# Kernel tuning notes

Measured on AMD Instinct MI355X. Metric: run time of the kernel, lower is better.

Reference implementation:

```python
import jax
import jax.numpy as jnp
from jax import lax

D_MODEL = 1024
BATCH = 4
SEQ = 8192
DEPTH = 2

CTX_LEN = 256
GRID_W = 64
N_BRANCH = 3
BRANCH_W = 512
MLA_HEADS = 8
MLA_NOPE = 64
MLA_ROPE = 32
MLA_QK = MLA_NOPE + MLA_ROPE
MLA_V = BRANCH_W // MLA_HEADS
MLA_Q_LORA = 256
MLA_KV_LORA = 128
GLA_HEADS = 4
GLA_DK = (D_MODEL // 2) // GLA_HEADS
GLA_DV = BRANCH_W // GLA_HEADS
GLA_GATE_RANK = 16
GLA_GATE_NORMALIZER = 16.0
RET_HEADS = 4
RET_DK = BRANCH_W // RET_HEADS
RET_DV = BRANCH_W // RET_HEADS
D_FF = 2816
CONV_W = 3
CHUNK = 64
Q_BLOCK = 128
ROPE_THETA = 10000.0
RET_THETA = 10000.0
EPS = 1e-6
F32 = jnp.float32

IN_LAYOUT = (
    ('mla_q', MLA_Q_LORA),
    ('mla_kv', MLA_KV_LORA),
    ('mla_kr', MLA_ROPE),
    ('gla_q', GLA_HEADS * GLA_DK),
    ('gla_k', GLA_HEADS * GLA_DK),
    ('gla_v', GLA_HEADS * GLA_DV),
    ('gla_g', GLA_HEADS * GLA_DV),
    ('gla_rf', GLA_GATE_RANK),
    ('gla_rb', GLA_GATE_RANK),
    ('ret_q', RET_HEADS * RET_DK),
    ('ret_k', RET_HEADS * RET_DK),
    ('ret_v', RET_HEADS * RET_DV),
    ('ret_g', RET_HEADS * RET_DV),
    ('gate_mla', D_MODEL),
    ('gate_gla', D_MODEL),
    ('gate_ret', D_MODEL),
)
N_IN = sum(width for _, width in IN_LAYOUT)
CTX_SIDE = ('mla_kv', 'mla_kr', 'gla_k', 'gla_v', 'gla_rf', 'gla_rb', 'ret_k', 'ret_v')
QUERY_SIDE = ('mla_q', 'gla_q', 'gla_g', 'ret_q', 'ret_g', 'gate_mla', 'gate_gla', 'gate_ret')


def rms_norm(x, w=None):
    x32 = x.astype(F32)
    y = x32 * lax.rsqrt(jnp.mean(x32 * x32, axis=-1, keepdims=True) + EPS)
    if w is not None:
        y = y * w.astype(F32)
    return y.astype(x.dtype)


def modulate(x, shift, scale):
    return x * (1 + scale) + shift


def split_heads(t, n_heads):
    b, s, _ = t.shape
    return t.reshape(b, s, n_heads, -1).transpose(0, 2, 1, 3)


def merge_heads(t):
    b, h, s, d = t.shape
    return t.transpose(0, 2, 1, 3).reshape(b, s, h * d)


def in_proj(a, w, names):
    out, start = {}, 0
    for name, width in IN_LAYOUT:
        if name in names:
            out[name] = a @ w[:, start:start + width]
        start += width
    return out


def rope_tables(pos, dim, theta):
    inv = theta ** (-jnp.arange(dim // 2, dtype=F32) * 2.0 / dim)
    ang = pos.astype(F32)[:, None] * inv[None, :]
    return jnp.cos(ang), jnp.sin(ang)


def retention_tables(pos):
    inv = 1.0 / (RET_THETA ** jnp.linspace(0.0, 1.0, RET_DK // 2, dtype=F32))
    ang = pos.astype(F32)[:, None] * inv[None, :]
    return jnp.cos(ang), jnp.sin(ang)


def rotate_half(x, cos, sin):
    n = x.shape[-1] // 2
    x1, x2 = x[..., :n], x[..., n:]
    return jnp.concatenate([x1 * cos - x2 * sin, x1 * sin + x2 * cos], axis=-1).astype(x.dtype)


def axial_rope(x, tabs):
    cos_r, sin_r, cos_c, sin_c = tabs
    half = x.shape[-1] // 2
    return jnp.concatenate([rotate_half(x[..., :half], cos_r, sin_r),
                            rotate_half(x[..., half:], cos_c, sin_c)], axis=-1)


def mla_rope(t, tabs):
    if tabs is None:
        return t
    return jnp.concatenate([t[..., :MLA_NOPE], axial_rope(t[..., MLA_NOPE:], tabs)], axis=-1)


def mla_queries(cq, q_norm_a, w_qb, q_norm, tabs):
    q = split_heads(rms_norm(cq, q_norm_a) @ w_qb, MLA_HEADS)
    return mla_rope(rms_norm(q, q_norm), tabs)


def mla_keys_values(ckv, kr, kv_norm_a, w_kvb, k_norm, tabs):
    kv = split_heads(rms_norm(ckv, kv_norm_a) @ w_kvb, MLA_HEADS)
    b, h, t, _ = kv.shape
    k_rope = jnp.broadcast_to(kr[:, None], (b, h, t, MLA_ROPE))
    k = rms_norm(jnp.concatenate([kv[..., :MLA_NOPE], k_rope], axis=-1), k_norm)
    return mla_rope(k, tabs), kv[..., MLA_NOPE:]


def attend(q, k, v):
    s = jnp.einsum('bhqd,bhkd->bhqk', q, k, preferred_element_type=F32) * (MLA_QK ** -0.5)
    p = jax.nn.softmax(s, axis=-1).astype(v.dtype)
    return jnp.einsum('bhqk,bhkd->bhqd', p, v)


def blocked_attend(q, k, v):
    b, h, s, d = q.shape
    qb = jnp.moveaxis(q.reshape(b, h, s // Q_BLOCK, Q_BLOCK, d), 2, 0)
    ob = lax.map(lambda qi: attend(qi, k, v), qb)
    return jnp.moveaxis(ob, 0, 2).reshape(b, h, s, v.shape[-1])


def chunk_mask(inclusive):
    idx = jnp.arange(CHUNK)
    return idx[:, None] >= idx[None, :] if inclusive else idx[:, None] > idx[None, :]


def gla_chunk_scan(q, k, v, log_a, s0, inclusive):
    b_, h, t, dk = k.shape
    dv = v.shape[-1]
    n = t // CHUNK
    kc = k.reshape(b_, h, n, CHUNK, dk).astype(F32)
    vc = v.reshape(b_, h, n, CHUNK, dv).astype(F32)
    cum = jnp.cumsum(log_a.reshape(b_, h, n, CHUNK, dk).astype(F32), axis=3)
    cum_last = cum[:, :, :, -1]
    inc = jnp.einsum('bhnjd,bhnjv->bhndv', kc * jnp.exp(cum_last[:, :, :, None] - cum), vc)

    def step(s, xs):
        decay, u = xs
        return decay[..., None] * s + u, s

    s_final, s_start = lax.scan(step, s0, (jnp.moveaxis(jnp.exp(cum_last), 2, 0), jnp.moveaxis(inc, 2, 0)))
    if q is None:
        return None, s_final
    s_start = jnp.moveaxis(s_start, 0, 2)
    q_dec = q.reshape(b_, h, n, CHUNK, dk).astype(F32) * jnp.exp(cum)
    att = jnp.einsum('bhnid,bhnjd->bhnij', q_dec, kc * jnp.exp(-cum))
    att = jnp.where(chunk_mask(inclusive), att, 0.0)
    o = jnp.einsum('bhnij,bhnjv->bhniv', att, vc) + jnp.einsum('bhnid,bhndv->bhniv', q_dec, s_start)
    return o.reshape(b_, h, t, dv).astype(v.dtype), s_final


def ret_chunk_scan(q, k, v, log_g, s0, inclusive):
    b_, h, t, dk = k.shape
    dv = v.shape[-1]
    n = t // CHUNK
    idx = jnp.arange(CHUNK, dtype=F32)
    lg = log_g.astype(F32)
    kc = k.reshape(b_, h, n, CHUNK, dk).astype(F32)
    vc = v.reshape(b_, h, n, CHUNK, dv).astype(F32)
    zeta = jnp.exp((CHUNK - 1 - idx)[None, :] * lg[:, None])
    inc = jnp.einsum('bhnjd,bhnjv->bhndv', kc * zeta[None, :, None, :, None], vc)
    g_chunk = jnp.exp(CHUNK * lg)[None, :, None, None]

    def step(s, u):
        return g_chunk * s + u, s

    s_final, s_start = lax.scan(step, s0, jnp.moveaxis(inc, 2, 0))
    if q is None:
        return None, s_final
    s_start = jnp.moveaxis(s_start, 0, 2)
    mask = chunk_mask(inclusive)
    rel = jnp.where(mask, idx[:, None] - idx[None, :], 0.0)
    dmat = jnp.where(mask[None], jnp.exp(rel[None] * lg[:, None, None]), 0.0)
    xi = jnp.exp((idx + 1.0)[None, :] * lg[:, None])
    qc = q.reshape(b_, h, n, CHUNK, dk).astype(F32)
    att = jnp.einsum('bhnid,bhnjd->bhnij', qc, kc) * dmat[None, :, None]
    o = (jnp.einsum('bhnij,bhnjv->bhniv', att, vc)
         + jnp.einsum('bhnid,bhndv->bhniv', qc, s_start) * xi[None, :, None, :, None])
    return o.reshape(b_, h, t, dv).astype(v.dtype), s_final


def scan_both_directions(chunk_fn, q, k, v, dec_f, dec_b, s_f, s_b, per_token_decay):
    rev = lambda t: None if t is None else jnp.flip(t, axis=2)
    o_f, s_f = chunk_fn(q, k, v, dec_f, s_f, True)
    o_b, s_b = chunk_fn(rev(q), rev(k), rev(v), rev(dec_b) if per_token_decay else dec_b, s_b, False)
    o = None if q is None else o_f + rev(o_b)
    return o, s_f, s_b


def gla_log_decay(r, w2, b):
    return jax.nn.log_sigmoid((r @ w2 + b).astype(F32)) / GLA_GATE_NORMALIZER


def gated_head_norm(o, g, w):
    return merge_heads(rms_norm(o, w)).astype(g.dtype) * jax.nn.silu(g)


def gated_merge(ys, gs, b_gate, w_branch, w_out):
    out = None
    for n in range(N_BRANCH):
        term = jax.nn.sigmoid(gs[n] + b_gate[n]) * (ys[n] @ w_branch[n])
        out = term if out is None else out + term
    return out @ w_out


def token_mixers(a, ac, need_ctx, lat_tabs, ret_lat_tabs, ret_ctx_tabs, w_in, b_gate,
                 mla_q_norm_a, mla_w_qb, mla_kv_norm_a, mla_w_kvb, mla_q_norm, mla_k_norm,
                 gla_w_gk2, gla_b_gk, gla_o_norm, ret_decay, w_branch, w_out):
    bsz = a.shape[0]
    p = in_proj(a, w_in, CTX_SIDE + QUERY_SIDE)
    pc = in_proj(ac, w_in, CTX_SIDE + QUERY_SIDE if need_ctx else CTX_SIDE)

    k_c, v_c = mla_keys_values(pc['mla_kv'], pc['mla_kr'], mla_kv_norm_a, mla_w_kvb, mla_k_norm, None)
    k_l, v_l = mla_keys_values(p['mla_kv'], p['mla_kr'], mla_kv_norm_a, mla_w_kvb, mla_k_norm, lat_tabs)
    q_l = mla_queries(p['mla_q'], mla_q_norm_a, mla_w_qb, mla_q_norm, lat_tabs)
    y_mla = merge_heads(blocked_attend(q_l, jnp.concatenate([k_c, k_l], axis=2),
                                       jnp.concatenate([v_c, v_l], axis=2)))

    def gla_inputs(z, with_q):
        q = split_heads(z['gla_q'], GLA_HEADS) * (GLA_DK ** -0.5) if with_q else None
        k = split_heads(z['gla_k'], GLA_HEADS)
        v = split_heads(z['gla_v'], GLA_HEADS)
        la_f = split_heads(gla_log_decay(z['gla_rf'], gla_w_gk2[0], gla_b_gk[0]), GLA_HEADS)
        la_b = split_heads(gla_log_decay(z['gla_rb'], gla_w_gk2[1], gla_b_gk[1]), GLA_HEADS)
        return q, k, v, la_f, la_b

    zg = jnp.zeros((bsz, GLA_HEADS, GLA_DK, GLA_DV), F32)
    o_gc, sg_f, sg_b = scan_both_directions(gla_chunk_scan, *gla_inputs(pc, need_ctx), zg, zg, True)
    o_gl, _, _ = scan_both_directions(gla_chunk_scan, *gla_inputs(p, True), sg_f, sg_b, True)
    y_gla = gated_head_norm(o_gl, p['gla_g'], gla_o_norm)

    log_g = -jnp.exp(ret_decay.astype(F32))

    def ret_inputs(z, tabs, with_q):
        q = rotate_half(split_heads(z['ret_q'], RET_HEADS), *tabs) if with_q else None
        k = rotate_half(split_heads(z['ret_k'], RET_HEADS), *tabs) * (RET_DK ** -0.5)
        v = split_heads(z['ret_v'], RET_HEADS)
        return q, k, v

    zr = jnp.zeros((bsz, RET_HEADS, RET_DK, RET_DV), F32)
    o_rc, sr_f, sr_b = scan_both_directions(ret_chunk_scan, *ret_inputs(pc, ret_ctx_tabs, need_ctx),
                                            log_g[0], log_g[1], zr, zr, False)
    o_rl, _, _ = scan_both_directions(ret_chunk_scan, *ret_inputs(p, ret_lat_tabs, True),
                                      log_g[0], log_g[1], sr_f, sr_b, False)
    y_ret = gated_head_norm(o_rl, p['ret_g'], None)

    y = gated_merge((y_mla, y_gla, y_ret), (p['gate_mla'], p['gate_gla'], p['gate_ret']),
                    b_gate, w_branch, w_out)
    if not need_ctx:
        return y, None
    q_c = mla_queries(pc['mla_q'], mla_q_norm_a, mla_w_qb, mla_q_norm, None)
    y_c = gated_merge((merge_heads(attend(q_c, k_c, v_c)),
                       gated_head_norm(o_gc, pc['gla_g'], gla_o_norm),
                       gated_head_norm(o_rc, pc['ret_g'], None)),
                      (pc['gate_mla'], pc['gate_gla'], pc['gate_ret']), b_gate, w_branch, w_out)
    return y, y_c

# ... rest of the reference not shown
```

## Files before the change

### kernel.hip

```cpp
#include <hip/hip_runtime.h>
#include <hip/hip_bf16.h>
#include <hip/hip_cooperative_groups.h>
#include <cstdio>
#include <cstdint>
namespace cg = cooperative_groups;
#define DI __device__ __forceinline__
#define LAS __attribute__((address_space(3)))
namespace pg8 {
#define PG8_LAS __attribute__((address_space(3)))
typedef unsigned short bf16_t;
typedef short bf16x8 __attribute__((ext_vector_type(8)));
typedef float f32x4 __attribute__((ext_vector_type(4)));
typedef unsigned u32x4 __attribute__((ext_vector_type(4)));
constexpr int BM = 256, BK = 64, HALF = 128, HTB = HALF * BK * 2  , STAGE_BYTES = 8 * HTB, NXCD = 8, WGM = 8;

__host__ __device__ __forceinline__ int lds_byte(int r, int c) { const int st = (r >> 4) * 2 + (c >> 5), rr = r & 15, cc = c & 31, ob = rr * 64 + cc * 2; return st * 1024 + (ob ^ (((ob >> 9) & 1) << 5)); }
__host__ __device__ __forceinline__ void stage_rc(int b, int& R, int& C) { const int st = b / 1024, sb = b % 1024, swz = sb ^ (((sb >> 9) & 1) << 5); R = (st >> 1) * 16 + swz / 64; C = (st & 1) * 32 + (swz % 64) / 2; }
__host__ __device__ __forceinline__ int perm32(int rho) { const int n = rho >> 4, i = rho & 15; return 8 * (i >> 2) + 4 * n + (i & 3); }

struct Unit { int pm, pn; };
struct Gemm { const bf16_t* A; const bf16_t* Bt; int M, N, K, lda; };

struct StaticOrder {
    int nM, nN, nwg, G, c;
    __host__ __device__ void init(int M, int N, int G_, int c_) { nM = M / BM; nN = N / BM; nwg = nM * nN; G = G_; c = c_; }
    __host__ __device__ bool next(int i, Unit& u) const {
        const long L = (long)i * G + c; if (L >= nwg) return false;
        int wgid = (int)L; { const int q = nwg / NXCD, r = nwg % NXCD, xcd = wgid % NXCD, off = wgid / NXCD; wgid = (xcd < r ? xcd * (q + 1) : r * (q + 1) + (xcd - r) * q) + off; }
        const int nig = WGM * nN, gid = wgid / nig, fm = gid * WGM, gsz = (nM - fm) < WGM ? (nM - fm) : WGM;
        u.pm = fm + ((wgid % nig) % gsz); u.pn = (wgid % nig) / gsz; return true;
    }
    __device__ __forceinline__ void a_ready(const Unit&) const {}
    __device__ __forceinline__ void done(const Unit&) const {}
};

__device__ __forceinline__ unsigned cvt_pk_bf16(float lo, float hi) { unsigned r; asm volatile("v_cvt_pk_bf16_f32 %0, %1, %2" : "=v"(r) : "v"(lo), "v"(hi)); return r; }
template <class Epi, class Sched, bool ALIGN_EPI = false, bool SP2 = false>
__device__ __forceinline__ void gemm_phase(PG8_LAS unsigned char* lds, const Gemm g, const Sched& S, const Epi& E) {
    const int tid = threadIdx.x, wid = __builtin_amdgcn_readfirstlane(tid >> 6), lane = tid & 63, wr = wid >> 2, wc = wid & 3, fr = lane & 15, fq = lane >> 4;
    const int K = g.K, nt = K / BK;
    unsigned voffA[2], voffB[2];
#pragma unroll
    for (int i = 0; i < 2; ++i) { int R, C; stage_rc(tid * 16 + i * 8192, R, C); const int Rb = Epi::PERM ? ((R & ~31) + perm32(R & 31)) : R;
        voffA[i] = (unsigned)(R * g.lda + C) * 2u; voffB[i] = (unsigned)(Rb * K + C) * 2u; }
    const size_t kstep = (size_t)(BK * 2);
    const size_t hstep = (size_t)HALF * K * 2;
    const size_t tstep = 2 * hstep; const size_t hstepA = (size_t)HALF * g.lda * 2; const size_t tstepA = 2 * hstepA;
    const unsigned ldsw = (unsigned)wid * 1024u;
    const int aoff = lds_byte(wr * 64 + fr, fq * 8), boff = lds_byte(wc * 32 + fr, fq * 8);
#define PG8_SA(b, h) (((b) * 2 + (h)) * HTB)
#define PG8_SB(b, h) ((4 + (b) * 2 + (h)) * HTB)
#define PG8_STAGE(bufoff, gbase, voff) do { _Pragma("unroll") for (int _i = 0; _i < 2; ++_i) \
        __builtin_amdgcn_global_load_lds((const unsigned*)((const char*)(gbase) + (voff)[_i]), (PG8_LAS unsigned*)(lds + (bufoff) + ldsw + _i * 8192), 16, 0, 0); } while (0)
#define PG8_LDA(dst, b, h) do { _Pragma("unroll") for (int m = 0; m < 4; ++m) _Pragma("unroll") for (int k = 0; k < 2; ++k) dst[m][k] = *(const PG8_LAS bf16x8*)(lds + PG8_SA(b, h) + aoff + m * 2048 + k * 1024); } while (0)
#define PG8_LDB(dst, b, h) do { _Pragma("unroll") for (int n = 0; n < 2; ++n) _Pragma("unroll") for (int k = 0; k < 2; ++k) dst[n][k] = *(const PG8_LAS bf16x8*)(lds + PG8_SB(b, h) + boff + n * 2048 + k * 1024); } while (0)
#define PG8_MMA(ai, bj, At, Bt) do { __builtin_amdgcn_s_setprio(1); _Pragma("unroll") for (int m = 0; m < 4; ++m) _Pragma("unroll") for (int n = 0; n < 2; ++n) _Pragma("unroll") for (int k = 0; k < 2; ++k) \
        acc[ai][bj][m][n] = __builtin_amdgcn_mfma_f32_16x16x32_bf16(Bt[n][k], At[m][k], acc[ai][bj][m][n], 0, 0, 0); __builtin_amdgcn_s_setprio(0); } while (0)
#define PG8_WAIT_V(n) asm volatile("s_waitcnt vmcnt(" #n ")" ::: "memory")
#define PG8_WAIT_L(n) asm volatile("s_waitcnt lgkmcnt(" #n ")" ::: "memory")
#define PG8_BAR __builtin_amdgcn_s_barrier()
#define PG8_SCHED __builtin_amdgcn_sched_barrier(0)
    Unit cur, nxt; int ui = 0;
    if (!S.next(0, cur)) return;
    f32x4 acc[2][2][4][2];
#pragma unroll
    for (int a = 0; a < 2; ++a)
#pragma unroll
        for (int b = 0; b < 2; ++b)
#pragma unroll
            for (int m = 0; m < 4; ++m)
#pragma unroll
                for (int n = 0; n < 2; ++n) acc[a][b][m][n] = (f32x4){0.f, 0.f, 0.f, 0.f};
    bf16x8 At[4][2], B0[2][2], B1[2][2];
    const char* cA = (const char*)g.A + (size_t)cur.pm * tstepA; const char* cB = (const char*)g.Bt + (size_t)cur.pn * tstep;
    S.a_ready(cur);
    if constexpr (SP2) {
        PG8_STAGE(PG8_SB(0, 0), cB, voffB); PG8_STAGE(PG8_SB(0, 1), cB + hstep, voffB); PG8_STAGE(PG8_SA(0, 0), cA, voffA); PG8_STAGE(PG8_SA(0, 1), cA + hstepA, voffA);
        if (wr == 1) PG8_BAR;
        PG8_WAIT_V(2); PG8_BAR;
// ... 207 lines not shown
        for (int i = 0; i < 32; ++i) scr[(2 * i + (lane >> 5)) * 33 + (lane & 31)] = tv[i];
        asm volatile("s_waitcnt lgkmcnt(0)" ::: "memory");
        const int c = lane & 7;
#pragma unroll
        for (int j = 0; j < 4; ++j) { const int n = (lane >> 3) + 8 * j; const LAS float* s = scr + (8 * c) * 33 + n;
            u32x4 o; o.x = pk2(s[0 * 33], s[1 * 33]); o.y = pk2(s[2 * 33], s[3 * 33]); o.z = pk2(s[4 * 33], s[5 * 33]); o.w = pk2(s[6 * 33], s[7 * 33]);
            *(u32x4*)(J.WT + (size_t)(n0 + n) * J.K + k0 + 8 * c) = o; }
        asm volatile("s_waitcnt lgkmcnt(0)" ::: "memory");
    }
}
DI void phase_wconv_mixer(const Params& P, int l, LAS unsigned char* lds) {
    const int tid = threadIdx.x, wave = tid >> 6, lane = tid & 63, gw = blockIdx.x * NWAVES + wave, ngw = gridDim.x * NWAVES;
    LAS float* scr = (LAS float*)lds + wave * (64 * 33);
    bf16_t* WT = (bf16_t*)(P.ws + WS_WT);
    const float* win = P.in[I_WIN] + (size_t)l * 1024 * NIN;
    TJob j;
    j = TJob{win, 1024, NIN, WT + WT_IN, 512, 1, nullptr}; transpose_job(j, scr, gw, ngw, lane);
    j = TJob{win, 1024, NIN, WT + WT_IN + (size_t)512 * 1024, 3072, 2, nullptr}; transpose_job(j, scr, gw, ngw, lane);
    j = TJob{win, 1024, NIN, WT + WT_IN + (size_t)3584 * 1024, 4096, 3, nullptr}; transpose_job(j, scr, gw, ngw, lane);
    j = TJob{P.in[I_WQB] + (size_t)l * 256 * 768, 256, 768, WT + WT_QB, 768, 4, P.in[I_QNA] + l * 256}; transpose_job(j, scr, gw, ngw, lane);
    j = TJob{P.in[I_WKVB] + (size_t)l * 128 * 1024, 128, 1024, WT + WT_KVB, 1024, 5, P.in[I_KVNA] + l * 128}; transpose_job(j, scr, gw, ngw, lane);
    for (int n = 0; n < 3; ++n) { j = TJob{P.in[I_WBR] + ((size_t)l * 3 + n) * 512 * 1024, 512, 1024, WT + WT_BR + (size_t)n * 1024 * 512, 1024, 0, nullptr}; transpose_job(j, scr, gw, ngw, lane); }
    j = TJob{P.in[I_WOUT] + (size_t)l * 1024 * 1024, 1024, 1024, WT + WT_OUT, 1024, 0, nullptr}; transpose_job(j, scr, gw, ngw, lane);
}
DI void phase_wconv_ffn(const Params& P, int l, LAS unsigned char* lds) {
    const int tid = threadIdx.x, wave = tid >> 6, lane = tid & 63, gw = blockIdx.x * NWAVES + wave, ngw = gridDim.x * NWAVES;
    LAS float* scr = (LAS float*)lds + wave * (64 * 33);
    bf16_t* WT = (bf16_t*)(P.ws + WS_WT);
    TJob j;
    j = TJob{P.in[I_WF1] + (size_t)l * 1024 * 5632, 1024, 5632, WT + WT_F1, 5632, 6, nullptr}; transpose_job(j, scr, gw, ngw, lane);
    j = TJob{P.in[I_WF2] + (size_t)l * 2816 * 1024, 2816, 1024, WT + WT_F2, 1024, 0, nullptr}; transpose_job(j, scr, gw, ngw, lane);
}

DI void phase_norm(const float* __restrict__ hl, const float* __restrict__ hc, const float* __restrict__ nw, const float* __restrict__ MODl, int ishift, int iscale, bf16_t* __restrict__ A, int nrows) {
    const int tid = threadIdx.x, wave = tid >> 6, lane = tid & 63, gw = blockIdx.x * NWAVES + wave, ngw = gridDim.x * NWAVES;
    f32x4 nx[4];
#define NLOAD(dst, m_) do { const float* xr_ = (m_) >= TL ? hc + (size_t)((m_) - TL) * DM : hl + (size_t)(m_) * DM; \
        _Pragma("unroll") for (int j = 0; j < 4; ++j) dst[j] = *(const f32x4*)(xr_ + 4 * lane + 256 * j); } while (0)
    if (gw < nrows) NLOAD(nx, gw);
    for (int m = gw; m < nrows; m += ngw) {
        f32x4 v[4];
#pragma unroll
        for (int j = 0; j < 4; ++j) v[j] = nx[j];
        if (m + ngw < nrows) NLOAD(nx, m + ngw);
        int b, pos, isctx; rowinfo(m, b, pos, isctx);
        const float* mod = MODl + (size_t)(isctx ? 4 : b) * 6144;
        float ss = 0.f;
#pragma unroll
        for (int j = 0; j < 4; ++j) ss += (v[j].x * v[j].x + v[j].y * v[j].y) + (v[j].z * v[j].z + v[j].w * v[j].w);
        const float rstd = rsqrtf(wave_sum(ss) * (1.f / DM) + EPS);
#pragma unroll
        for (int j = 0; j < 4; ++j) { const int c = 4 * lane + 256 * j;
            const f32x4 w = *(const f32x4*)(nw + c), sh = *(const f32x4*)(mod + ishift * 1024 + c), sc = *(const f32x4*)(mod + iscale * 1024 + c);
            const f32x4 y = v[j] * rstd * w * (sc + 1.f) + sh;
            u32x2 o; o.x = pk2(y.x, y.y); o.y = pk2(y.z, y.w);
            *(u32x2*)(A + (size_t)m * DM + c) = o; }
    }
#undef NLOAD
}
#include <cstdlib>
#include <vector>

#define XB_TMO      128
#define XB_XCNT(j)  (256  + 64 * (j))
#define XB_XSUB(j)  (1280 + 64 * (j))
#define XB_XGEN(j)  (2304 + 64 * (j))
#define XB_TOP      3328
#define XB_TOPGEN   3392
#define XCD_BAR_WORDS 3456
#define XB_SPIN_CAP (1u << 18)

__device__ __forceinline__ unsigned xb_ld(unsigned* p)              { return __hip_atomic_load(p, __ATOMIC_RELAXED, __HIP_MEMORY_SCOPE_AGENT); }
__device__ __forceinline__ unsigned xb_add(unsigned* p, unsigned v) { return __hip_atomic_fetch_add(p, v, __ATOMIC_RELAXED, __HIP_MEMORY_SCOPE_AGENT); }
__device__ __forceinline__ unsigned xb_xcc_id() { return (unsigned)__builtin_amdgcn_s_getreg((3 << 11) | 20) & 0xFu; }
#define XB_SPIN(cond, bar) do { unsigned _sp = 0; while (cond) { __builtin_amdgcn_s_sleep(1); \
    if ((++_sp & 255u) == 0u) { if (xb_ld(&(bar)[XB_TMO])) break; if (_sp > XB_SPIN_CAP) { atomicAdd(&(bar)[XB_TMO], 1u); break; } } } } while (0)

struct XcdBarrier {
// ... 19 lines not shown
    }
    nloc = mine > 0u ? mine : 1u; nx = cnt > 0u ? cnt : 1u;
}

__device__ __forceinline__ void xcd_barrier(const XcdBarrier& b) {
    asm volatile("s_waitcnt vmcnt(0)" ::: "memory");
    __syncthreads();
    if (threadIdx.x == 0) {
        unsigned* bar = b.bar;
        __builtin_amdgcn_s_waitcnt(0);
        unsigned nloc = b.st[0], nx = b.st[1];
        if (nloc == 0u) { xcd_barrier_complete(bar, b.x, nloc, nx); b.st[0] = nloc; b.st[1] = nx; }
        const unsigned old = xb_add(&bar[XB_XSUB(b.x)], 1u);
        const unsigned gen = old / nloc;
        if (old + 1u == (gen + 1u) * nloc) {
            __builtin_amdgcn_fence(__ATOMIC_RELEASE, "agent");
            asm volatile("s_waitcnt vmcnt(0)" ::: "memory");
            const unsigned og = xb_add(&bar[XB_TOP], 1u);
            const unsigned tg = og / nx;
            if (og + 1u == (tg + 1u) * nx) xb_add(&bar[XB_TOPGEN], 1u);
            else XB_SPIN(xb_ld(&bar[XB_TOPGEN]) == tg, bar);
            __builtin_amdgcn_fence(__ATOMIC_ACQUIRE, "agent");
            xb_add(&bar[XB_XGEN(b.x)], 1u);
            asm volatile("s_waitcnt vmcnt(0)" ::: "memory");
        } else {
            XB_SPIN(xb_ld(&bar[XB_XGEN(b.x)]) == gen, bar);
            __builtin_amdgcn_fence(__ATOMIC_ACQUIRE, "agent");
            asm volatile("s_waitcnt vmcnt(0)" ::: "memory");
        }
    }
    __syncthreads();
}

enum { EM_PLAIN = 0, EM_KV, EM_BIG, EM_GATES, EM_BRANCH, EM_RES, EM_FFNIN, EM_INPROJ };
template <int MODE> struct Epi {
    static constexpr bool PERM = true, AFTER_DRAIN = false;
    bf16_t* O0; int ld0; bf16_t* O1; int ld1;
    const bf16_t* Gsrc;
    const float* fa;
    const float* hin_l; const float* hin_c; float* hout_l; float* hout_c;
    int ipar;
    DI void emit(int row, int col, f32x4 v0, f32x4 v1) const {
        float f[8] = {v0[0], v0[1], v0[2], v0[3], v1[0], v1[1], v1[2], v1[3]};
        if (MODE == EM_INPROJ) {
            if (col < 512) { *(u32x4*)(O1 + (size_t)row * 512 + col) = pack8(f); return; }
            col -= 512;
        }
        if (MODE == EM_PLAIN) {
            *(u32x4*)(O0 + (size_t)row * ld0 + col) = pack8(f);
        } else if (MODE == EM_KV) {
            if (col < 512) *(u32x4*)(O0 + (size_t)row * 768 + col) = pack8(f);
            else           *(u32x4*)(O1 + (size_t)row * 512 + (col - 512)) = pack8(f);
        } else if (MODE == EM_FFNIN) {
            if (col < DFF) *(u32x4*)(O0 + (size_t)row * DFF + col) = pack8(f);
            else           *(u32x4*)(O1 + (size_t)row * DFF + (col - DFF)) = pack8(f);
        } else if (MODE == EM_BIG || MODE == EM_INPROJ) {
            const float QS = 0.08838834764831845f;
            if (col < 512) { for (int i = 0; i < 8; ++i) f[i] *= QS; }
            else if (col >= 1536 && col < 2560) {
                int b, pos, isctx; rowinfo(row, b, pos, isctx);
                const int sp = isctx ? pos : CTX + pos;
                const int g = ((col - 1536) & 127) >> 3;
                const f32x2* rot = (const f32x2*)fa + (size_t)sp * 64 + 4 * g;
                const float sc = col >= 2048 ? QS : 1.f;
#pragma unroll
                for (int e = 0; e < 4; ++e) { const f32x2 cs = rot[e]; const float x1 = f[e], x2 = f[4 + e];
                    f[e] = (x1 * cs.x - x2 * cs.y) * sc; f[4 + e] = (x1 * cs.y + x2 * cs.x) * sc; }
            }
            *(u32x4*)(O0 + (size_t)row * 3072 + col) = pack8(f);
        } else if (MODE == EM_GATES) {
            if (col < 1024) {
                bf16_t* p = O1 + (size_t)row * 1024 + col; float on[8]; unpack8(*(const u32x4*)p, on);
#pragma unroll
                for (int i = 0; i < 8; ++i) f[i] = on[i] * f[i] * sigmoidf_(f[i]);
                *(u32x4*)p = pack8(f);
            } else {
                const int cc = col - 1024; const f32x4 b0 = *(const f32x4*)(fa + cc), b1 = *(const f32x4*)(fa + cc + 4);
                const float bb[8] = {b0[0], b0[1], b0[2], b0[3], b1[0], b1[1], b1[2], b1[3]};
#pragma unroll
                for (int i = 0; i < 8; ++i) f[i] = sigmoidf_(f[i] + bb[i]);
                *(u32x4*)(O0 + (size_t)row * 3072 + cc) = pack8(f);
            }
        } else if (MODE == EM_BRANCH) {
            float g[8]; unpack8(*(const u32x4*)(Gsrc + (size_t)row * 3072 + col), g);
            bf16_t* p = O0 + (size_t)row * 1024 + col;
            if (ipar > 0) { float pr[8]; unpack8(*(const u32x4*)p, pr);
#pragma unroll
                for (int i = 0; i < 8; ++i) f[i] = pr[i] + g[i] * f[i]; }
            else {
#pragma unroll
                for (int i = 0; i < 8; ++i) f[i] = g[i] * f[i]; }
            *(u32x4*)p = pack8(f);
        } else if (MODE == EM_RES) {
            int b, pos, isctx; rowinfo(row, b, pos, isctx);
            const float* hi_ = isctx ? hin_c + (size_t)(row - TL) * DM : hin_l + (size_t)row * DM;
            float* ho_ = isctx ? hout_c + (size_t)(row - TL) * DM : hout_l + (size_t)row * DM;
            const float* mod = fa + (size_t)(isctx ? 4 : b) * 6144 + ipar * 1024 + col;
            const f32x4 m0 = *(const f32x4*)mod, m1 = *(const f32x4*)(mod + 4);
            const f32x4 h0 = *(const f32x4*)(hi_ + col), h1 = *(const f32x4*)(hi_ + col + 4);
            *(f32x4*)(ho_ + col) = h0 + m0 * v0; *(f32x4*)(ho_ + col + 4) = h1 + m1 * v1;
        }
    }
    DI void operator()(const pg8::f32x4 (&acc)[2][2][4][2], const pg8::Unit& u, int wr, int wc, int fr, int fq) const {
#pragma unroll
        for (int ai = 0; ai < 2; ++ai)
#pragma unroll
            for (int m = 0; m < 4; ++m) { const int row = u.pm * 256 + ai * 128 + wr * 64 + m * 16 + fr;
#pragma unroll
                for (int bj = 0; bj < 2; ++bj) { const int col = u.pn * 256 + bj * 128 + wc * 32 + 8 * fq;
                    emit(row, col, acc[ai][bj][m][0], acc[ai][bj][m][1]); } }
    }
};

DI float dpp_ror1(float x) { return __int_as_float(__builtin_amdgcn_update_dpp(0, __float_as_int(x), 0x121, 0xf, 0xf, false)); }
DI float dpp_ror15(float x) { return __int_as_float(__builtin_amdgcn_update_dpp(0, __float_as_int(x), 0x12F, 0xf, 0xf, false)); }
DI float gelu_gate(float x, float u) { const float t2 = (-1.5957691216057308f * 1.4426950408889634f) * (x + 0.044715f * x * x * x); return x * __builtin_amdgcn_rcpf(1.f + __builtin_amdgcn_exp2f(t2)) * u; }
struct EpiFfnConv {
    static constexpr bool PERM = true, AFTER_DRAIN = false;
    bf16_t* ACT; float* HALO; const float* wdw; const float* bdw; LAS float* X;
    DI void operator()(const pg8::f32x4 (&acc)[2][2][4][2], const pg8::Unit& u, int wr, int wc, int fr, int fq) const {
        const int ch = 128 * u.pn + 32 * wc + 8 * fq, xc = 32 * wc + 8 * fq;
        float w0[8], w1[8], w2[8], bb[8];
#pragma unroll
        for (int k = 0; k < 8; ++k) { w0[k] = wdw[ch + k]; w1[k] = wdw[DFF + ch + k]; w2[k] = wdw[2 * DFF + ch + k]; bb[k] = bdw[ch + k]; }
#pragma unroll
// ... 87 lines not shown
                        if (fq == 0) RS[(lr * 2 + bj) * 4 + wc] = ss; } }
            asm volatile("s_waitcnt lgkmcnt(0)" ::: "memory"); __builtin_amdgcn_s_barrier(); asm volatile("" ::: "memory");
#pragma unroll
            for (int ai = 0; ai < 2; ++ai)
#pragma unroll
                for (int m = 0; m < 4; ++m) { const int lr = ai * 128 + wr * 64 + m * 16 + fr, row = u.pm * 256 + lr;
#pragma unroll
                    for (int bj = 0; bj < 2; ++bj) { const int col = u.pn * 256 + bj * 128 + wc * 32 + 8 * fq, hd = 2 * u.pn + bj, cw = wc * 32 + 8 * fq;
                        bf16_t* p = OF + (size_t)row * 1024 + col;
                        float a[8], b[8]; unpack8(*(const u32x4*)p, a); unpack8(*(const u32x4*)(OB + (size_t)row * 1024 + col), b);
                        const f32x4 t = *(const LAS f32x4*)(RS + (lr * 2 + bj) * 4);
                        const float rstd = rsqrtf(((t[0] + t[1]) + (t[2] + t[3])) * (1.f / 128.f) + EPS);
                        float f[8];
#pragma unroll
                        for (int k = 0; k < 8; ++k) { const float g = acc[ai][bj][m][k >> 2][k & 3]; const float w = hd < 4 ? gon[cw + k] : 1.f;
                            f[k] = (a[k] + b[k]) * rstd * w * g * sigmoidf_(g); }
                        *(u32x4*)p = pack8(f); } }
        } else {
#pragma unroll
            for (int ai = 0; ai < 2; ++ai)
#pragma unroll
                for (int m = 0; m < 4; ++m) { const int row = u.pm * 256 + ai * 128 + wr * 64 + m * 16 + fr;
#pragma unroll
                    for (int bj = 0; bj < 2; ++bj) { const int cc = u.pn * 256 + bj * 128 + wc * 32 + 8 * fq - 1024;
                        const f32x4 b0 = *(const f32x4*)(bgate + cc), b1 = *(const f32x4*)(bgate + cc + 4);
                        float f[8];
#pragma unroll
                        for (int k = 0; k < 8; ++k) f[k] = sigmoidf_(acc[ai][bj][m][k >> 2][k & 3] + (k < 4 ? b0[k & 3] : b1[k & 3]));
                        *(u32x4*)(G3 + (size_t)row * 3072 + cc) = pack8(f); } }
        }
    }
};
DI void run_gemm_gates(LAS unsigned char* lds, const bf16_t* A, const bf16_t* Bt, int M, const EpiGates& E) {
    pg8::Gemm g{A, Bt, M, 4096, 1024, 1024}; pg8::StaticOrder S; S.init(M, 4096, (int)gridDim.x, (int)blockIdx.x);
    pg8::gemm_phase<EpiGates, pg8::StaticOrder, true, true>((PG8_LAS unsigned char*)lds, g, S, E);
}
template <int MODE>
DI void run_gemm(LAS unsigned char* lds, const bf16_t* A, int lda, const bf16_t* Bt, int M, int N, int K, const Epi<MODE>& E) {
    int Kop = K; if (K < 512) asm volatile("" : "+s"(Kop));
    pg8::Gemm g{A, Bt, M, N, Kop, lda}; pg8::StaticOrder S; S.init(M, N, (int)gridDim.x, (int)blockIdx.x);
    pg8::gemm_phase<Epi<MODE>, pg8::StaticOrder, true, true>((PG8_LAS unsigned char*)lds, g, S, E);
}
DI void run_gemm_ffnconv(LAS unsigned char* lds, const bf16_t* A, const bf16_t* Bt, int M, const EpiFfnConv& E) {
    pg8::Gemm g{A, Bt, M, 5632, 1024, 1024}; pg8::StaticOrder S; S.init(M, 5632, (int)gridDim.x, (int)blockIdx.x);
    pg8::gemm_phase<EpiFfnConv, pg8::StaticOrder, true, true>((PG8_LAS unsigned char*)lds, g, S, E);
}

DI void phase_qkpost(const Params& P, int l, LAS unsigned* lmax, const bool probe = false) {
    const int tid = threadIdx.x, wave = tid >> 6, lane = tid & 63, gw = blockIdx.x * NWAVES + wave, ngw = gridDim.x * NWAVES;
    const bf16_t* __restrict__ SM = (const bf16_t*)(P.ws + WS_SM); bf16_t* __restrict__ Q = (bf16_t*)(P.ws + WS_Q); bf16_t* __restrict__ K = (bf16_t*)(P.ws + WS_K); bf16_t* __restrict__ V = (bf16_t*)(P.ws + WS_V);
    const f32x2* __restrict__ ROPE = (const f32x2*)(P.ws + WS_ROPE);
    const float* qn = P.in[I_QN] + l * 96; const float* kn = P.in[I_KN] + l * 96;
    const int s = lane & 7, h = lane >> 3;
    float qnw[12], knw[12];
#pragma unroll
    for (int i = 0; i < 8; ++i) { qnw[i] = qn[8 * s + i]; knw[i] = kn[8 * s + i]; }
#pragma unroll
    for (int i = 0; i < 4; ++i) { qnw[8 + i] = qn[64 + 4 * s + i]; knw[8 + i] = kn[64 + 4 * s + i]; }
    const bool second = (s & 2) != 0;
    constexpr float QC = 0.10206207261596575f * 1.4426950408889634f;
    if (tid < 64) lmax[tid] = 0u;
    __syncthreads();
    u32x2 n_cq, n_kr, n_qr; unsigned n_ckv; u32x4 n_qn, n_kn, n_v;
#define QLOAD(m_) do { const bf16_t* sm_ = SM + (size_t)(m_) * 512; n_cq = *(const u32x2*)(sm_ + 4 * lane); n_ckv = *(const unsigned*)(sm_ + 256 + 2 * lane); n_kr = *(const u32x2*)(sm_ + 384 + 4 * s); \
        n_qn = *(const u32x4*)(Q + (size_t)(m_) * 768 + 64 * h + 8 * s); n_qr = *(const u32x2*)(Q + (size_t)(m_) * 768 + 512 + 32 * h + 4 * s); \
        n_kn = *(const u32x4*)(K + (size_t)(m_) * 768 + 64 * h + 8 * s); n_v = *(const u32x4*)(V + (size_t)(m_) * 512 + 8 * lane); } while (0)
    if (gw < TA) QLOAD(gw);
    for (int m = gw; m < TA; m += ngw) {
        const u32x2 cq = n_cq, krr = n_kr, qrr = n_qr; const unsigned ckv = n_ckv; const u32x4 qnn = n_qn, knn = n_kn, vraw = n_v;
        if (m + ngw < TA) QLOAD(m + ngw);
        int b, pos, isctx; rowinfo(m, b, pos, isctx);
        float a0 = bflo(cq.x), a1 = bfhi(cq.x), a2 = bflo(cq.y), a3 = bfhi(cq.y), c0 = bflo(ckv), c1 = bfhi(ckv);
        const float s_q = rsqrtf(wave_sum(a0 * a0 + a1 * a1 + a2 * a2 + a3 * a3) * (1.f / 256.f) + EPS);
        const float s_kv = rsqrtf(wave_sum(c0 * c0 + c1 * c1) * (1.f / 128.f) + EPS);
        float cs[4], sn[4];
        if (!isctx) { const f32x2* rp = ROPE + ((s < 4) ? (pos >> 6) : 128 + (pos & 63)) * 8 + 4 * (s & 1);
#pragma unroll
// ... 460 lines not shown
        }
#undef ROWBASE
#undef SC_LOADQK
#undef SC_LOADV
#undef SC_STOREQK
    }
    __syncthreads();
}

constexpr int PH_PER_LAYER = 13, N_PHASES = 1 + 2 * PH_PER_LAYER;
#ifndef PHEN
#define PHEN(q) 1
#endif
#ifdef PROBE_GEMM
#define REPG for (int rep_ = 0; rep_ < 2; ++rep_)
#else
#define REPG
#endif
#ifdef PROBE_EW
#define REPE for (int rep_ = 0; rep_ < 2; ++rep_)
#else
#define REPE
#endif
#define PH(k) if (lo <= (k) && (k) < hi && ((k) == lo || (xcd_barrier(xbar), true)))
template <int l>
DI void layer_program(const Params& P, int lo, int hi, LAS unsigned char* lds, unsigned char* lds_raw, const XcdBarrier& xbar) {
    constexpr int base = 1 + PH_PER_LAYER * l;
    constexpr int Mlat = (l == 0) ? TA : TL;
#define WSP(T, off) ((T*)(P.ws + (off)))
#define MODL (WSP(const float, WS_MOD) + (size_t)l * 5 * 6144)
#define HIN_L ((l == 0) ? P.in[I_X] : (const float*)P.out)
#define HIN_C ((l == 0) ? P.in[I_CTX] : WSP(const float, WS_HC))
    PH(base + 0) if (PHEN(0)) REPE { if (blockIdx.x == 0 && threadIdx.x < 64) WSP(unsigned, WS_QKM)[threadIdx.x] = 0u;
        phase_norm(HIN_L, HIN_C, P.in[I_N1W] + l * DM, MODL, 0, 1, WSP(bf16_t, WS_A), TA); if (l > 0) phase_wconv_mixer(P, l, lds); }
    PH(base + 1) if (PHEN(1)) { Epi<EM_INPROJ> E{}; E.O0 = WSP(bf16_t, WS_R4); E.O1 = WSP(bf16_t, WS_SM); E.fa = WSP(const float, WS_ROT); run_gemm<EM_INPROJ>(lds, WSP(bf16_t, WS_A), 1024, WSP(bf16_t, WS_WT) + WT_IN, TA, 3584, 1024, E); }
    PH(base + 2) if (PHEN(6)) phase_scan(P, l, (char*)lds_raw, 1);
    PH(base + 3) if (PHEN(6)) phase_scan(P, l, (char*)lds_raw, 2);
    PH(base + 4) if (PHEN(2)) REPG { { Epi<EM_PLAIN> E{}; E.O0 = WSP(bf16_t, WS_Q); E.ld0 = 768; run_gemm<EM_PLAIN>(lds, WSP(bf16_t, WS_SM), 512, WSP(bf16_t, WS_WT) + WT_QB, TA, 768, 256, E); }
                  { Epi<EM_KV> E2{}; E2.O0 = WSP(bf16_t, WS_K); E2.O1 = WSP(bf16_t, WS_V); run_gemm<EM_KV>(lds, WSP(bf16_t, WS_SM) + 256, 512, WSP(bf16_t, WS_WT) + WT_KVB, TA, 1024, 128, E2); } }
    PH(base + 5) if (PHEN(3)) {
#ifdef PROBE_EW
        phase_qkpost(P, l, (LAS unsigned*)lds, true);
#endif
        phase_qkpost(P, l, (LAS unsigned*)lds); }
    PH(base + 6) if (PHEN(4)) phase_attention(P, l, (char*)lds_raw, WSP(bf16_t, WS_Q), 768);
    PH(base + 7) if (PHEN(8)) { EpiGates E{}; E.G3 = WSP(bf16_t, WS_R4); E.OF = WSP(bf16_t, WS_OF); E.OB = WSP(const bf16_t, WS_OB); E.bgate = P.in[I_BGATE] + (size_t)l * 3072; E.gon = P.in[I_GON] + l * 128; E.RS = (LAS float*)(lds + 131072);
                   run_gemm_gates(lds, WSP(bf16_t, WS_A), WSP(bf16_t, WS_WT) + WT_IN + (size_t)3584 * 1024, Mlat, E); }
    PH(base + 8) if (PHEN(9)) REPG {
        { Epi<EM_BRANCH> E{}; E.O0 = WSP(bf16_t, WS_OB); E.Gsrc = WSP(bf16_t, WS_R4); E.ipar = 0; run_gemm<EM_BRANCH>(lds, WSP(bf16_t, WS_Q), 768, WSP(bf16_t, WS_WT) + WT_BR, Mlat, 1024, 512, E); }
        { Epi<EM_BRANCH> E{}; E.O0 = WSP(bf16_t, WS_OB); E.Gsrc = WSP(bf16_t, WS_R4) + 1024; E.ipar = 1; run_gemm<EM_BRANCH>(lds, WSP(bf16_t, WS_OF), 1024, WSP(bf16_t, WS_WT) + WT_BR + (size_t)1024 * 512, Mlat, 1024, 512, E); }
        { Epi<EM_BRANCH> E{}; E.O0 = WSP(bf16_t, WS_OB); E.Gsrc = WSP(bf16_t, WS_R4) + 2048; E.ipar = 2; run_gemm<EM_BRANCH>(lds, WSP(bf16_t, WS_OF) + 512, 1024, WSP(bf16_t, WS_WT) + WT_BR + (size_t)2048 * 512, Mlat, 1024, 512, E); } }
    PH(base + 9) if (PHEN(10)) { Epi<EM_RES> E{}; E.fa = MODL; E.ipar = 2; E.hin_l = HIN_L; E.hin_c = HIN_C; E.hout_l = P.out; E.hout_c = WSP(float, WS_HC);
                   run_gemm<EM_RES>(lds, WSP(bf16_t, WS_OB), 1024, WSP(bf16_t, WS_WT) + WT_OUT, Mlat, 1024, 1024, E); }
    PH(base + 10) if (PHEN(11)) REPE { phase_norm(P.out, WSP(const float, WS_HC), P.in[I_N2W] + l * DM, MODL, 3, 4, WSP(bf16_t, WS_A), Mlat); phase_wconv_ffn(P, l, lds); }
    PH(base + 11) if (PHEN(12)) { EpiFfnConv E{}; E.ACT = WSP(bf16_t, WS_G); E.HALO = WSP(float, WS_U); E.wdw = P.in[I_WDW] + (size_t)l * 3 * DFF; E.bdw = P.in[I_BDW] + (size_t)l * DFF; E.X = (LAS float*)(lds + 131072);
                   run_gemm_ffnconv(lds, WSP(bf16_t, WS_A), WSP(bf16_t, WS_WT) + WT_F1, Mlat, E); }
    PH(base + 12) if (PHEN(14)) { phase_convfix_mine(P, l, Mlat); Epi<EM_RES> E{}; E.fa = MODL; E.ipar = 5; E.hin_l = P.out; E.hin_c = WSP(const float, WS_HC); E.hout_l = P.out; E.hout_c = WSP(float, WS_HC);
                   run_gemm<EM_RES>(lds, WSP(bf16_t, WS_G), DFF, WSP(bf16_t, WS_WT) + WT_F2, Mlat, 1024, DFF, E); }
}
__global__ void __launch_bounds__(NTHREADS, 2) fwd_kernel(Params P) {
    extern __shared__ __attribute__((aligned(16))) unsigned char lds_raw[];
    LAS unsigned char* lds = (LAS unsigned char*)lds_raw;
    cg::grid_group grid = cg::this_grid();
    const int lo = P.ph_lo, hi = P.ph_hi;
    Params* G = (Params*)(P.ws + WS_PAR + (size_t)blockIdx.x * 256);
    if (threadIdx.x == 0) {
#pragma unroll
        for (int i = 0; i < 26; ++i) G->in[i] = P.in[i];
        G->out = P.out; G->ws = P.ws; G->ph_lo = lo; G->ph_hi = hi;
    }
    __syncthreads();
    asm volatile("" ::: "memory");
    const Params& Q = *G;
    if (threadIdx.x < 4) ((LAS unsigned*)(lds + LDS_BARW))[threadIdx.x] = 0u;
    __syncthreads();
    const XcdBarrier xbar = xcd_barrier_post((unsigned*)(P.ws + WS_BAR), (volatile LAS unsigned*)(lds + LDS_BARW));
    if (lo < 0) grid.sync();
    PH(0) REPE { phase_prologue(Q, lds); __syncthreads(); phase_wconv_mixer(Q, 0, lds); __syncthreads(); }
    layer_program<0>(Q, lo, hi, lds, lds_raw, xbar);
    layer_program<1>(Q, lo, hi, lds, lds_raw, xbar);
#ifdef PROBE_SYNC
    for (int i = 0; i < 20; ++i) xcd_barrier(xbar);
#endif
}

#ifndef N_LAUNCH_MODE
#define N_LAUNCH_MODE 1
#endif
extern "C" void kernel_launch(void* const* d_in, const int* in_sizes, int n_in, void* d_out, int out_size, void* d_ws, size_t ws_size, hipStream_t stream) {
    static int grid_blocks = 0;
    if (!grid_blocks) {
// ... 26 lines not shown
```

Measured before the change: 6.062 ms.

## Split-K the context rows of output and FFN-down GEMMs into partial sums

The context-token rows of the out-projection and FFN-down GEMMs are split off and computed as split-K slices of K=256 that write fp32 partials. The partials are reduced, gated and added to the residual inside the following norm phase. Slice start blocks are staggered so the small context GEMMs spread across more workgroups instead of a few tiles running the full K. This costs extra fp32 partial traffic, adds a reduction in the norm phase, and introduces a new lda/ldb split in the GEMM descriptor.

After: 5.995 ms (median of 2 runs). No clear change (-1.1%).

```diff
diff --git a/kernel.hip b/kernel.hip
--- a/kernel.hip
+++ b/kernel.hip
@@ -19,7 +19,7 @@
 __host__ __device__ __forceinline__ int perm32(int rho) { const int n = rho >> 4, i = rho & 15; return 8 * (i >> 2) + 4 * n + (i & 3); }
 
 struct Unit { int pm, pn; };
-struct Gemm { const bf16_t* A; const bf16_t* Bt; int M, N, K, lda; };
+struct Gemm { const bf16_t* A; const bf16_t* Bt; int M, N, K, lda, ldb; };
 
 struct StaticOrder {
     int nM, nN, nwg, G, c;
@@ -42,9 +42,9 @@
     unsigned voffA[2], voffB[2];
 #pragma unroll
     for (int i = 0; i < 2; ++i) { int R, C; stage_rc(tid * 16 + i * 8192, R, C); const int Rb = Epi::PERM ? ((R & ~31) + perm32(R & 31)) : R;
-        voffA[i] = (unsigned)(R * g.lda + C) * 2u; voffB[i] = (unsigned)(Rb * K + C) * 2u; }
+        voffA[i] = (unsigned)(R * g.lda + C) * 2u; voffB[i] = (unsigned)(Rb * g.ldb + C) * 2u; }
     const size_t kstep = (size_t)(BK * 2);
-    const size_t hstep = (size_t)HALF * K * 2;
+    const size_t hstep = (size_t)HALF * g.ldb * 2;
     const size_t tstep = 2 * hstep; const size_t hstepA = (size_t)HALF * g.lda * 2; const size_t tstepA = 2 * hstepA;
     const unsigned ldsw = (unsigned)wid * 1024u;
     const int aoff = lds_byte(wr * 64 + fr, fq * 8), boff = lds_byte(wc * 32 + fr, fq * 8);
@@ -318,7 +318,8 @@
     j = TJob{P.in[I_WF2] + (size_t)l * 2816 * 1024, 2816, 1024, WT + WT_F2, 1024, 0, nullptr}; transpose_job(j, scr, gw, ngw, lane);
 }
 
-DI void phase_norm(const float* __restrict__ hl, const float* __restrict__ hc, const float* __restrict__ nw, const float* __restrict__ MODl, int ishift, int iscale, bf16_t* __restrict__ A, int nrows) {
+DI void phase_norm(const float* __restrict__ hl, const float* hc, const float* __restrict__ nw, const float* __restrict__ MODl, int ishift, int iscale, bf16_t* __restrict__ A, int nrows,
+                   const float* __restrict__ part = nullptr, int nparts = 0, const float* __restrict__ pmod = nullptr, float* hc_out = nullptr) {
     const int tid = threadIdx.x, wave = tid >> 6, lane = tid & 63, gw = blockIdx.x * NWAVES + wave, ngw = gridDim.x * NWAVES;
     f32x4 nx[4];
 #define NLOAD(dst, m_) do { const float* xr_ = (m_) >= TL ? hc + (size_t)((m_) - TL) * DM : hl + (size_t)(m_) * DM; \
@@ -330,6 +331,13 @@
         for (int j = 0; j < 4; ++j) v[j] = nx[j];
         if (m + ngw < nrows) NLOAD(nx, m + ngw);
         int b, pos, isctx; rowinfo(m, b, pos, isctx);
+        if (part != nullptr && isctx) {
+#pragma unroll
+            for (int j = 0; j < 4; ++j) { const int c = 4 * lane + 256 * j; f32x4 acc = {0.f, 0.f, 0.f, 0.f};
+                for (int s = 0; s < nparts; ++s) acc += *(const f32x4*)(part + ((size_t)s * TC + (m - TL)) * DM + c);
+                v[j] += *(const f32x4*)(pmod + c) * acc;
+                *(f32x4*)(hc_out + (size_t)(m - TL) * DM + c) = v[j]; }
+        }
         const float* mod = MODl + (size_t)(isctx ? 4 : b) * 6144;
         float ss = 0.f;
 #pragma unroll
@@ -415,7 +423,7 @@
     __syncthreads();
 }
 
-enum { EM_PLAIN = 0, EM_KV, EM_BIG, EM_GATES, EM_BRANCH, EM_RES, EM_FFNIN, EM_INPROJ };
+enum { EM_PLAIN = 0, EM_KV, EM_BIG, EM_GATES, EM_BRANCH, EM_RES, EM_FFNIN, EM_INPROJ, EM_PART };
 template <int MODE> struct Epi {
     static constexpr bool PERM = true, AFTER_DRAIN = false;
     bf16_t* O0; int ld0; bf16_t* O1; int ld1;
@@ -474,6 +482,9 @@
 #pragma unroll
                 for (int i = 0; i < 8; ++i) f[i] = g[i] * f[i]; }
             *(u32x4*)p = pack8(f);
+        } else if (MODE == EM_PART) {
+            float* o_ = hout_c + (size_t)row * DM + col;
+            *(f32x4*)o_ = v0; *(f32x4*)(o_ + 4) = v1;
         } else if (MODE == EM_RES) {
             int b, pos, isctx; rowinfo(row, b, pos, isctx);
             const float* hi_ = isctx ? hin_c + (size_t)(row - TL) * DM : hin_l + (size_t)row * DM;
@@ -627,17 +638,23 @@
     }
 };
 DI void run_gemm_gates(LAS unsigned char* lds, const bf16_t* A, const bf16_t* Bt, int M, const EpiGates& E) {
-    pg8::Gemm g{A, Bt, M, 4096, 1024, 1024}; pg8::StaticOrder S; S.init(M, 4096, (int)gridDim.x, (int)blockIdx.x);
+    pg8::Gemm g{A, Bt, M, 4096, 1024, 1024, 1024}; pg8::StaticOrder S; S.init(M, 4096, (int)gridDim.x, (int)blockIdx.x);
     pg8::gemm_phase<EpiGates, pg8::StaticOrder, true, true>((PG8_LAS unsigned char*)lds, g, S, E);
 }
 template <int MODE>
 DI void run_gemm(LAS unsigned char* lds, const bf16_t* A, int lda, const bf16_t* Bt, int M, int N, int K, const Epi<MODE>& E) {
     int Kop = K; if (K < 512) asm volatile("" : "+s"(Kop));
-    pg8::Gemm g{A, Bt, M, N, Kop, lda}; pg8::StaticOrder S; S.init(M, N, (int)gridDim.x, (int)blockIdx.x);
+    pg8::Gemm g{A, Bt, M, N, Kop, lda, Kop}; pg8::StaticOrder S; S.init(M, N, (int)gridDim.x, (int)blockIdx.x);
     pg8::gemm_phase<Epi<MODE>, pg8::StaticOrder, true, true>((PG8_LAS unsigned char*)lds, g, S, E);
 }
+template <int MODE>
+DI void run_gemm_slice(LAS unsigned char* lds, const bf16_t* A, int lda, const bf16_t* Bt, int ldb, int M, int N, int K, const Epi<MODE>& E, int boff) {
+    int Kop = K; asm volatile("" : "+s"(Kop));
+    pg8::Gemm g{A, Bt, M, N, Kop, lda, ldb}; pg8::StaticOrder S; S.init(M, N, (int)gridDim.x, (int)((blockIdx.x + gridDim.x - boff) % gridDim.x));
+    pg8::gemm_phase<Epi<MODE>, pg8::StaticOrder, true, true>((PG8_LAS unsigned char*)lds, g, S, E);
+}
 DI void run_gemm_ffnconv(LAS unsigned char* lds, const bf16_t* A, const bf16_t* Bt, int M, const EpiFfnConv& E) {
-    pg8::Gemm g{A, Bt, M, 5632, 1024, 1024}; pg8::StaticOrder S; S.init(M, 5632, (int)gridDim.x, (int)blockIdx.x);
+    pg8::Gemm g{A, Bt, M, 5632, 1024, 1024, 1024}; pg8::StaticOrder S; S.init(M, 5632, (int)gridDim.x, (int)blockIdx.x);
     pg8::gemm_phase<EpiFfnConv, pg8::StaticOrder, true, true>((PG8_LAS unsigned char*)lds, g, S, E);
 }
 
@@ -1164,7 +1181,8 @@
 #define HIN_L ((l == 0) ? P.in[I_X] : (const float*)P.out)
 #define HIN_C ((l == 0) ? P.in[I_CTX] : WSP(const float, WS_HC))
     PH(base + 0) if (PHEN(0)) REPE { if (blockIdx.x == 0 && threadIdx.x < 64) WSP(unsigned, WS_QKM)[threadIdx.x] = 0u;
-        phase_norm(HIN_L, HIN_C, P.in[I_N1W] + l * DM, MODL, 0, 1, WSP(bf16_t, WS_A), TA); if (l > 0) phase_wconv_mixer(P, l, lds); }
+        if (l == 0) phase_norm(HIN_L, HIN_C, P.in[I_N1W] + l * DM, MODL, 0, 1, WSP(bf16_t, WS_A), TA);
+        else phase_norm(HIN_L, HIN_C, P.in[I_N1W] + l * DM, MODL, 0, 1, WSP(bf16_t, WS_A), TA, WSP(const float, WS_OF), 11, WSP(const float, WS_MOD) + (size_t)4 * 6144 + 5 * 1024, WSP(float, WS_HC)); if (l > 0) phase_wconv_mixer(P, l, lds); }
     PH(base + 1) if (PHEN(1)) { Epi<EM_INPROJ> E{}; E.O0 = WSP(bf16_t, WS_R4); E.O1 = WSP(bf16_t, WS_SM); E.fa = WSP(const float, WS_ROT); run_gemm<EM_INPROJ>(lds, WSP(bf16_t, WS_A), 1024, WSP(bf16_t, WS_WT) + WT_IN, TA, 3584, 1024, E); }
     PH(base + 2) if (PHEN(6)) phase_scan(P, l, (char*)lds_raw, 1);
     PH(base + 3) if (PHEN(6)) phase_scan(P, l, (char*)lds_raw, 2);
@@ -1182,13 +1200,22 @@
         { Epi<EM_BRANCH> E{}; E.O0 = WSP(bf16_t, WS_OB); E.Gsrc = WSP(bf16_t, WS_R4); E.ipar = 0; run_gemm<EM_BRANCH>(lds, WSP(bf16_t, WS_Q), 768, WSP(bf16_t, WS_WT) + WT_BR, Mlat, 1024, 512, E); }
         { Epi<EM_BRANCH> E{}; E.O0 = WSP(bf16_t, WS_OB); E.Gsrc = WSP(bf16_t, WS_R4) + 1024; E.ipar = 1; run_gemm<EM_BRANCH>(lds, WSP(bf16_t, WS_OF), 1024, WSP(bf16_t, WS_WT) + WT_BR + (size_t)1024 * 512, Mlat, 1024, 512, E); }
         { Epi<EM_BRANCH> E{}; E.O0 = WSP(bf16_t, WS_OB); E.Gsrc = WSP(bf16_t, WS_R4) + 2048; E.ipar = 2; run_gemm<EM_BRANCH>(lds, WSP(bf16_t, WS_OF) + 512, 1024, WSP(bf16_t, WS_WT) + WT_BR + (size_t)2048 * 512, Mlat, 1024, 512, E); } }
-    PH(base + 9) if (PHEN(10)) { Epi<EM_RES> E{}; E.fa = MODL; E.ipar = 2; E.hin_l = HIN_L; E.hin_c = HIN_C; E.hout_l = P.out; E.hout_c = WSP(float, WS_HC);
-                   run_gemm<EM_RES>(lds, WSP(bf16_t, WS_OB), 1024, WSP(bf16_t, WS_WT) + WT_OUT, Mlat, 1024, 1024, E); }
-    PH(base + 10) if (PHEN(11)) REPE { phase_norm(P.out, WSP(const float, WS_HC), P.in[I_N2W] + l * DM, MODL, 3, 4, WSP(bf16_t, WS_A), Mlat); phase_wconv_ffn(P, l, lds); }
+    PH(base + 9) if (PHEN(10)) { { Epi<EM_RES> E{}; E.fa = MODL; E.ipar = 2; E.hin_l = HIN_L; E.hin_c = HIN_C; E.hout_l = P.out; E.hout_c = WSP(float, WS_HC);
+                   run_gemm<EM_RES>(lds, WSP(bf16_t, WS_OB), 1024, WSP(bf16_t, WS_WT) + WT_OUT, TL, 1024, 1024, E); }
+        if (l == 0) {
+            for (int s = 0; s < 4; ++s) { Epi<EM_PART> E{}; E.hout_c = WSP(float, WS_OF) + (size_t)s * TC * DM;
+                run_gemm_slice<EM_PART>(lds, WSP(bf16_t, WS_OB) + (size_t)TL * 1024 + s * 256, 1024, WSP(bf16_t, WS_WT) + WT_OUT + s * 256, 1024, TC, 1024, 256, E, 16 * s); } } }
+    PH(base + 10) if (PHEN(11)) REPE { if (l == 0) phase_norm(P.out, P.in[I_CTX], P.in[I_N2W] + l * DM, MODL, 3, 4, WSP(bf16_t, WS_A), Mlat, WSP(const float, WS_OF), 4, MODL + (size_t)4 * 6144 + 2 * 1024, WSP(float, WS_HC));
+        else phase_norm(P.out, WSP(const float, WS_HC), P.in[I_N2W] + l * DM, MODL, 3, 4, WSP(bf16_t, WS_A), Mlat);
+        phase_wconv_ffn(P, l, lds); }
     PH(base + 11) if (PHEN(12)) { EpiFfnConv E{}; E.ACT = WSP(bf16_t, WS_G); E.HALO = WSP(float, WS_U); E.wdw = P.in[I_WDW] + (size_t)l * 3 * DFF; E.bdw = P.in[I_BDW] + (size_t)l * DFF; E.X = (LAS float*)(lds + 131072);
                    run_gemm_ffnconv(lds, WSP(bf16_t, WS_A), WSP(bf16_t, WS_WT) + WT_F1, Mlat, E); }
-    PH(base + 12) if (PHEN(14)) { phase_convfix_mine(P, l, Mlat); Epi<EM_RES> E{}; E.fa = MODL; E.ipar = 5; E.hin_l = P.out; E.hin_c = WSP(const float, WS_HC); E.hout_l = P.out; E.hout_c = WSP(float, WS_HC);
-                   run_gemm<EM_RES>(lds, WSP(bf16_t, WS_G), DFF, WSP(bf16_t, WS_WT) + WT_F2, Mlat, 1024, DFF, E); }
+    PH(base + 12) if (PHEN(14)) { phase_convfix_mine(P, l, TL);
+        { Epi<EM_RES> E{}; E.fa = MODL; E.ipar = 5; E.hin_l = P.out; E.hin_c = WSP(const float, WS_HC); E.hout_l = P.out; E.hout_c = WSP(float, WS_HC);
+          run_gemm<EM_RES>(lds, WSP(bf16_t, WS_G), DFF, WSP(bf16_t, WS_WT) + WT_F2, TL, 1024, DFF, E); }
+        if (l == 0) {
+            for (int s = 0; s < 11; ++s) { Epi<EM_PART> E{}; E.hout_c = WSP(float, WS_OF) + (size_t)s * TC * DM;
+                run_gemm_slice<EM_PART>(lds, WSP(bf16_t, WS_G) + (size_t)TL * DFF + s * 256, DFF, WSP(bf16_t, WS_WT) + WT_F2 + s * 256, DFF, TC, 1024, 256, E, 16 * s); } } }
 }
 __global__ void __launch_bounds__(NTHREADS, 2) fwd_kernel(Params P) {
     extern __shared__ __attribute__((aligned(16))) unsigned char lds_raw[];
```
